# Kernel optimization log

Measured on AMD Instinct MI355X. Metric: run time of the kernel, lower is better.

Reference implementation:

```python
"""Two-layer hybrid decoder trunk (YOCO-style dual path).

Layer pattern (DEPTH=2): [A] short gated convolution layer, then [B] forgetting-attention layer.
Every layer: macaron pair of half-step SwiGLU FFNs around the token mixer, each sub-layer wrapped
in sandwich RMSNorm (pre-norm on the input, post-norm on the output, post-norm output added to the
residual; FFN halves added with weight 1/2).
The B layers do not project their own keys/values: one shared K, V and per-head forget-gate
cumulative log-decay are computed once from the residual stream after the last A layer
(including its second FFN) and reused by every B layer, which keeps only its own query/output-gate
and output projections.

Inputs: x (BATCH, SEQ, D_MODEL) float32 plus weights. Output: (BATCH, SEQ, D_MODEL).
"""
import math
import jax, jax.numpy as jnp
from jax import lax

D_MODEL = 1024
BATCH = 16
SEQ = 2048
DEPTH = 2

N_A = max(1, DEPTH // 2)
N_B = DEPTH - N_A
N_HEADS = 16
HEAD_DIM = D_MODEL // N_HEADS
D_FF = 2816
CONV_WIDTH = 3
Q_BLOCK = 128
RMS_EPS = 1e-6


def rms_norm(x, g):
    xf = x.astype(jnp.float32)
    y = xf * lax.rsqrt(jnp.mean(xf * xf, axis=-1, keepdims=True) + RMS_EPS)
    return (y * g.astype(jnp.float32)).astype(x.dtype)


def swiglu(x, w_in, w_out):
    gate, up = jnp.split(x @ w_in, 2, axis=-1)
    return (jax.nn.silu(gate) * up) @ w_out


def short_conv_mixer(x, w_in, conv_k, w_out):
    b_gate, c_gate, h = jnp.split(x @ w_in, 3, axis=-1)
    u = c_gate * h
    y = lax.conv_general_dilated(
        u, conv_k[:, None, :].astype(u.dtype),
        window_strides=(1,), padding=[(CONV_WIDTH - 1, 0)],
        dimension_numbers=("NWC", "WIO", "NWC"),
        feature_group_count=D_MODEL)
    return (b_gate * y) @ w_out


def shared_kv(x, kv_g, kv_w, forget_b):
    bsz, seq, _ = x.shape
    p = rms_norm(x, kv_g) @ kv_w
    k = p[..., :D_MODEL].reshape(bsz, seq, N_HEADS, HEAD_DIM).transpose(0, 2, 1, 3)
    v = p[..., D_MODEL:2 * D_MODEL].reshape(bsz, seq, N_HEADS, HEAD_DIM).transpose(0, 2, 1, 3)
    f_logit = (p[..., 2 * D_MODEL:] + forget_b).astype(jnp.float32)
    log_f = jax.nn.log_sigmoid(f_logit)
    c = jnp.cumsum(log_f, axis=1).transpose(0, 2, 1)
    return k, v, c


def forgetting_attention(x, k, v, c, w_qg, w_o):
    bsz, seq, _ = x.shape
    n_blk = seq // Q_BLOCK
    q, gate = jnp.split(x @ w_qg, 2, axis=-1)
    q = q.reshape(bsz, seq, N_HEADS, HEAD_DIM).transpose(0, 2, 1, 3)
    q_blocks = q.reshape(bsz, N_HEADS, n_blk, Q_BLOCK, HEAD_DIM).transpose(2, 0, 1, 3, 4)
    c_blocks = c.reshape(bsz, N_HEADS, n_blk, Q_BLOCK).transpose(2, 0, 1, 3)
    k_pos = jnp.arange(seq)
    scale = 1.0 / math.sqrt(HEAD_DIM)

    def attend_block(args):
        qb, cb, i = args
        s = jnp.einsum("bhqd,bhkd->bhqk", qb, k, preferred_element_type=jnp.float32) * scale
        s = s + cb[..., None] - c[:, :, None, :]
        q_pos = i * Q_BLOCK + jnp.arange(Q_BLOCK)
        s = jnp.where(k_pos[None, :] <= q_pos[:, None], s, -jnp.inf)
        p = jax.nn.softmax(s, axis=-1)
        return jnp.einsum("bhqk,bhkd->bhqd", p.astype(v.dtype), v)

    o = lax.map(attend_block, (q_blocks, c_blocks, jnp.arange(n_blk)))
    o = o.transpose(1, 0, 3, 2, 4).reshape(bsz, seq, D_MODEL)
    return (jax.nn.sigmoid(gate) * o) @ w_o


def setup_inputs(seed: int = 0) -> dict:
    key = jax.random.key(seed)
    ks = jax.random.split(key, 24)
    f32 = jnp.float32

    def w(k, shape, fan_in):
        return jax.random.normal(k, shape, f32) * fan_in ** -0.5

    def gain(k, shape):
        return 1.0 + 0.05 * jax.random.normal(k, shape, f32)

    return {
        "x": jax.random.normal(ks[0], (BATCH, SEQ, D_MODEL), f32),
        "ffn1_pre_g": gain(ks[1], (DEPTH, D_MODEL)),
        "ffn1_post_g": gain(ks[2], (DEPTH, D_MODEL)),
        "ffn1_w_in": w(ks[3], (DEPTH, D_MODEL, 2 * D_FF), D_MODEL),
        "ffn1_w_out": w(ks[4], (DEPTH, D_FF, D_MODEL), D_FF),
        "mix_pre_g": gain(ks[5], (DEPTH, D_MODEL)),
        "mix_post_g": gain(ks[6], (DEPTH, D_MODEL)),
        "ffn2_pre_g": gain(ks[7], (DEPTH, D_MODEL)),
        "ffn2_post_g": gain(ks[8], (DEPTH, D_MODEL)),
        "ffn2_w_in": w(ks[9], (DEPTH, D_MODEL, 2 * D_FF), D_MODEL),
        "ffn2_w_out": w(ks[10], (DEPTH, D_FF, D_MODEL), D_FF),
        "conv_w_in": w(ks[11], (N_A, D_MODEL, 3 * D_MODEL), D_MODEL),
        "conv_k": w(ks[12], (N_A, CONV_WIDTH, D_MODEL), CONV_WIDTH),
        "conv_w_out": w(ks[13], (N_A, D_MODEL, D_MODEL), D_MODEL),
        "kv_g": gain(ks[14], (D_MODEL,)),
        "kv_w": w(ks[15], (D_MODEL, 2 * D_MODEL + N_HEADS), D_MODEL),
        "forget_b": jax.random.uniform(ks[16], (N_HEADS,), f32, 1.0, 3.0),
        "attn_w_qg": w(ks[17], (N_B, D_MODEL, 2 * D_MODEL), D_MODEL),
        "attn_w_o": w(ks[18], (N_B, D_MODEL, D_MODEL), D_MODEL),
    }


def reference(x, ffn1_pre_g, ffn1_post_g, ffn1_w_in, ffn1_w_out, mix_pre_g, mix_post_g,
              ffn2_pre_g, ffn2_post_g, ffn2_w_in, ffn2_w_out, conv_w_in, conv_k, conv_w_out,
              kv_g, kv_w, forget_b, attn_w_qg, attn_w_o):
    k = v = c = None
    for l in range(DEPTH):
        if l == N_A:
            k, v, c = shared_kv(x, kv_g, kv_w, forget_b)
        h = swiglu(rms_norm(x, ffn1_pre_g[l]), ffn1_w_in[l], ffn1_w_out[l])
        x = x + 0.5 * rms_norm(h, ffn1_post_g[l])
        xn = rms_norm(x, mix_pre_g[l])
        if l < N_A:
            m = short_conv_mixer(xn, conv_w_in[l], conv_k[l], conv_w_out[l])
        else:
            j = l - N_A
            m = forgetting_attention(xn, k, v, c, attn_w_qg[j], attn_w_o[j])
        x = x + rms_norm(m, mix_post_g[l])
        h = swiglu(rms_norm(x, ffn2_pre_g[l]), ffn2_w_in[l], ffn2_w_out[l])
        x = x + 0.5 * rms_norm(h, ffn2_post_g[l])
    return x
```

## Files before the change

### kernel.hip

```cpp
#include <hip/hip_runtime.h>
#include <hip/hip_cooperative_groups.h>
#include <cstdio>
#include <cstdint>
namespace cg = cooperative_groups;
namespace pg8 {
#define PG8_LAS __attribute__((address_space(3)))
typedef unsigned short bf16_t;
typedef short bf16x8 __attribute__((ext_vector_type(8)));
typedef float f32x4 __attribute__((ext_vector_type(4)));
typedef unsigned u32x4 __attribute__((ext_vector_type(4)));
constexpr int BM = 256, BK = 64, HALF = 128, HTB = HALF * BK * 2  , STAGE_BYTES = 8 * HTB, NXCD = 8, WGM = 8;

__host__ __device__ __forceinline__ int lds_byte(int r, int c) { const int st = (r >> 4) * 2 + (c >> 5), rr = r & 15, cc = c & 31, ob = rr * 64 + cc * 2; return st * 1024 + (ob ^ (((ob >> 9) & 1) << 5)); }
__host__ __device__ __forceinline__ void stage_rc(int b, int& R, int& C) { const int st = b / 1024, sb = b % 1024, swz = sb ^ (((sb >> 9) & 1) << 5); R = (st >> 1) * 16 + swz / 64; C = (st & 1) * 32 + (swz % 64) / 2; }
__host__ __device__ __forceinline__ int perm32(int rho) { const int n = rho >> 4, i = rho & 15; return 8 * (i >> 2) + 4 * n + (i & 3); }

struct Unit { int pm, pn; };
struct Gemm { const bf16_t* A; const bf16_t* Bt; int M, N, K; };

struct StaticOrder {
    int nM, nN, nwg, G, c;
    __host__ __device__ void init(int M, int N, int G_, int c_) { nM = M / BM; nN = N / BM; nwg = nM * nN; G = G_; c = c_; }
    __host__ __device__ bool next(int i, Unit& u) const {
        const long L = (long)i * G + c; if (L >= nwg) return false;
// ... 81 lines not shown
            PG8_LDB(B0, 0, 0); PG8_SCHED; PG8_LDA(At, 0, 0); PG8_STAGE(PG8_SA(1, 1), a1 + hstep, voffA);
            PG8_WAIT_L(8); PG8_BAR; PG8_WAIT_L(0); PG8_MMA(0, 0, At, B0); PG8_BAR; PG8_SCHED;
            PG8_LDB(B1, 0, 1); PG8_STAGE(PG8_SB(0, 0), b2, voffB);
            PG8_BAR; PG8_WAIT_L(0); PG8_MMA(0, 1, At, B1); PG8_BAR;
            PG8_LDA(At, 0, 1); PG8_STAGE(PG8_SA(0, 0), a2, voffA);
            PG8_BAR; PG8_WAIT_L(0); PG8_MMA(1, 0, At, B0); PG8_BAR; PG8_SCHED;
            PG8_STAGE(PG8_SB(0, 1), b2 + hstep, voffB);
            PG8_WAIT_V(6); PG8_BAR; PG8_MMA(1, 1, At, B1); PG8_BAR;
            PG8_LDB(B0, 1, 0); PG8_SCHED; PG8_LDA(At, 1, 0); PG8_STAGE(PG8_SA(0, 1), a2 + hstep, voffA);
            PG8_WAIT_L(8); PG8_BAR; PG8_WAIT_L(0); PG8_MMA(0, 0, At, B0); PG8_BAR; PG8_SCHED;
            PG8_LDB(B1, 1, 1); PG8_STAGE(PG8_SB(1, 0), b3, voffB);
            PG8_BAR; PG8_WAIT_L(0); PG8_MMA(0, 1, At, B1); PG8_BAR;
            PG8_LDA(At, 1, 1); PG8_STAGE(PG8_SA(1, 0), a3, voffA);
            PG8_BAR; PG8_WAIT_L(0); PG8_MMA(1, 0, At, B0); PG8_BAR; PG8_SCHED;
            PG8_STAGE(PG8_SB(1, 1), b3 + hstep, voffB);
            PG8_WAIT_V(6); PG8_BAR; PG8_MMA(1, 1, At, B1); PG8_BAR;
            }
        }
        if constexpr (ALIGN_EPI) { if (wr == 0) PG8_BAR; }
        if constexpr (!Epi::AFTER_DRAIN) { E(acc, cur, wr, wc, fr, fq); S.done(cur); }
        if (!has_next) break;
#pragma unroll
        for (int a = 0; a < 2; ++a)
#pragma unroll
            for (int b = 0; b < 2; ++b)
#pragma unroll
                for (int m = 0; m < 4; ++m)
#pragma unroll
                    for (int n = 0; n < 2; ++n) acc[a][b][m][n] = (f32x4){0.f, 0.f, 0.f, 0.f};
        cur = nxt; cA = nA; cB = nB; ++ui;
        if constexpr (ALIGN_EPI) { if (wr == 1) PG8_BAR; }
    }
    PG8_WAIT_V(0);
    if constexpr (!ALIGN_EPI) { if (wr == 0) PG8_BAR; }
    PG8_BAR;
    if constexpr (Epi::AFTER_DRAIN) { E.fused(acc, cur, wr, wc, fr, fq, lds, wid, lane); S.done(cur); }
#undef PG8_SA
#undef PG8_SB
#undef PG8_STAGE
#undef PG8_LDA
#undef PG8_LDB
#undef PG8_MMA
#undef PG8_WAIT_V
#undef PG8_WAIT_L
#undef PG8_BAR
#undef PG8_SCHED
}
}
namespace pg8 {
enum { EM_PLAIN = 0, EM_SWIGLU = 1, EM_CONV = 2, EM_KV = 3, EM_QG = 4 };
struct EpiMulti {
    static constexpr bool PERM = true, AFTER_DRAIN = false;
    typedef __attribute__((address_space(1))) bf16_t* gbf; typedef __attribute__((address_space(1))) float* gf32;
    int mode; gbf O0; gbf O1; gf32 F; int ldc; float qscale;
    __device__ __forceinline__ static void st8(gbf p, f32x4 v0, f32x4 v1) { u32x4 w; w.x = cvt_pk_bf16(v0[0], v0[1]); w.y = cvt_pk_bf16(v0[2], v0[3]); w.z = cvt_pk_bf16(v1[0], v1[1]); w.w = cvt_pk_bf16(v1[2], v1[3]); *(__attribute__((address_space(1))) u32x4*)p = w; }
    __device__ __forceinline__ static f32x4 sigm(f32x4 g) { f32x4 r;
#pragma unroll
        for (int i = 0; i < 4; ++i) r[i] = __builtin_amdgcn_rcpf(1.0f + __builtin_amdgcn_exp2f(g[i] * -1.4426950408889634f)); return r; }
    __device__ __forceinline__ void operator()(const f32x4 (&acc)[2][2][4][2], const Unit& u, int wr, int wc, int fr, int fq) const {
        const int row0 = u.pm * BM + wr * 64 + fr, cl = wc * 32 + 8 * fq;
        if (mode == EM_PLAIN) {
#pragma unroll
            for (int ai = 0; ai < 2; ++ai)
#pragma unroll
                for (int m = 0; m < 4; ++m) { gbf rowp = O0 + (size_t)(row0 + ai * HALF + m * 16) * ldc + u.pn * BM + cl;
#pragma unroll
                    for (int bj = 0; bj < 2; ++bj) st8(rowp + bj * HALF, acc[ai][bj][m][0], acc[ai][bj][m][1]); }
        } else if (mode == EM_SWIGLU) {
#pragma unroll
            for (int ai = 0; ai < 2; ++ai)
#pragma unroll
                for (int m = 0; m < 4; ++m) { gbf rowp = O0 + (size_t)(row0 + ai * HALF + m * 16) * ldc + u.pn * HALF + cl;
                    const f32x4 g0 = acc[ai][0][m][0], g1 = acc[ai][0][m][1];
                    st8(rowp, g0 * sigm(g0) * acc[ai][1][m][0], g1 * sigm(g1) * acc[ai][1][m][1]); }
        } else if (mode == EM_CONV) {
            if (u.pn < 8) {
#pragma unroll
                for (int ai = 0; ai < 2; ++ai)
#pragma unroll
                    for (int m = 0; m < 4; ++m) { gbf rowp = O0 + (size_t)(row0 + ai * HALF + m * 16) * ldc + u.pn * HALF + cl;
                        st8(rowp, acc[ai][0][m][0] * acc[ai][1][m][0], acc[ai][0][m][1] * acc[ai][1][m][1]); }
            } else {
#pragma unroll
                for (int ai = 0; ai < 2; ++ai)
#pragma unroll
                    for (int m = 0; m < 4; ++m) { gbf rowp = O1 + (size_t)(row0 + ai * HALF + m * 16) * ldc + (u.pn - 8) * BM + cl;
#pragma unroll
                        for (int bj = 0; bj < 2; ++bj) st8(rowp + bj * HALF, acc[ai][bj][m][0], acc[ai][bj][m][1]); }
            }
        } else if (mode == EM_KV) {
            if (u.pn < 8) { gbf base = (u.pn < 4) ? O0 : O1; const int ct = (u.pn & 3) * BM + cl;
#pragma unroll
                for (int ai = 0; ai < 2; ++ai)
#pragma unroll
                    for (int m = 0; m < 4; ++m) { gbf rowp = base + (size_t)(row0 + ai * HALF + m * 16) * ldc + ct;
#pragma unroll
                        for (int bj = 0; bj < 2; ++bj) st8(rowp + bj * HALF, acc[ai][bj][m][0], acc[ai][bj][m][1]); }
            } else if (wc == 0 && fq < 2) {
#pragma unroll
                for (int ai = 0; ai < 2; ++ai)
#pragma unroll
                    for (int m = 0; m < 4; ++m) { gf32 fp = F + (size_t)(row0 + ai * HALF + m * 16) * 16 + 8 * fq;
                        *(__attribute__((address_space(1))) f32x4*)fp = acc[ai][0][m][0]; *(__attribute__((address_space(1))) f32x4*)(fp + 4) = acc[ai][0][m][1]; }
            }
        } else {
            const bool isq = u.pn < 4; gbf base = isq ? O0 : O1; const int ct = (u.pn & 3) * BM + cl;
#pragma unroll
            for (int ai = 0; ai < 2; ++ai)
#pragma unroll
                for (int m = 0; m < 4; ++m) { gbf rowp = base + (size_t)(row0 + ai * HALF + m * 16) * ldc + ct;
#pragma unroll
                    for (int bj = 0; bj < 2; ++bj) { f32x4 v0 = acc[ai][bj][m][0], v1 = acc[ai][bj][m][1];
                        if (isq) { v0 = v0 * qscale; v1 = v1 * qscale; } else { v0 = sigm(v0); v1 = sigm(v1); }
                        st8(rowp + bj * HALF, v0, v1); } }
        }
    }
};
}
#ifndef PG8_SP2
#define PG8_SP2 true
#endif
#include <hip/hip_bf16.h>
#include <cmath>
namespace attn_body {
using bf16=__hip_bfloat16;
using bf16x8=__attribute__((ext_vector_type(8)))short;
using s16x4=__attribute__((ext_vector_type(4)))short;
using f32x16=__attribute__((ext_vector_type(16)))float;
using u32x4=__attribute__((ext_vector_type(4)))unsigned;
using f32x4_t=__attribute__((ext_vector_type(4)))float;
constexpr int BATCH=16,NHEAD=16,SEQ=2048,D=64,DM=NHEAD*D;
constexpr int NW=8,QBLK=32,QB=QBLK*NW,KVBLK=64,NQB=SEQ/QB;
constexpr int ATTN_PITCH=DM, ATTN_UNIT_ROWS=QB;
__device__ __forceinline__ int crow(int r,int hi){return (r&3)+8*(r>>2)+4*hi;}
#define SBAR() __builtin_amdgcn_sched_barrier(0)
__device__ __forceinline__ void cmask(f32x16&p0,f32x16&p1,int jb,int qrel,int hi){
  const float NEG=-INFINITY; int kb=64*jb+4*hi;
  #pragma unroll
  for(int r=0;r<16;++r){int kv=kb+(r&3)+8*(r>>2); if(kv>qrel)p0[r]=NEG; if(kv+32>qrel)p1[r]=NEG;}
}

constexpr int NSLOT=3, SLOTB=8192;
constexpr int LDS_K=0, LDS_V=NSLOT*SLOTB, LDS_WS=2*NSLOT*SLOTB, LDS_OST=LDS_WS+NW*64*4, LDS_CT=LDS_OST+NW*4096, LDS_BYTES=LDS_CT+SEQ*4;
constexpr float C2=0.125f*1.4426950408889634f;
__device__ __forceinline__ void glds16(const void*gsrc,unsigned lds_dst){unsigned keep;
  asm volatile("s_mov_b32 %0, m0\n\ts_mov_b32 m0, %2\n\ts_nop 0\n\tglobal_load_lds_dwordx4 %1, off\n\ts_mov_b32 m0, %0":"=&s"(keep):"v"(gsrc),"s"(lds_dst):"memory");}
__device__ __forceinline__ float max3f(float a,float b,float c){float r;asm("v_max3_f32 %0, %1, %2, %3":"=v"(r):"v"(a),"v"(b),"v"(c));return r;}
__device__ __forceinline__ float max2f(float a,float b){float r;asm("v_max_f32_e32 %0, %1, %2":"=v"(r):"v"(a),"v"(b));return r;}
__device__ __forceinline__ float fadd_s(float a,float b){float r;asm("v_add_f32_e32 %0, %1, %2":"=v"(r):"v"(a),"v"(b));return r;}
__device__ __forceinline__ float fsub_s(float a,float b){float r;asm("v_sub_f32_e32 %0, %1, %2":"=v"(r):"v"(a),"v"(b));return r;}
typedef float f32x2_t __attribute__((ext_vector_type(2))); typedef __bf16 bf16x2_t __attribute__((ext_vector_type(2)));
__device__ __forceinline__ unsigned cvtpk_s(float lo,float hi){f32x2_t v={lo,hi};bf16x2_t b=__builtin_convertvector(v,bf16x2_t);return __builtin_bit_cast(unsigned,b);}
#define WAIT_BAR(N) asm volatile("s_waitcnt vmcnt(" #N ") lgkmcnt(0)\n\ts_barrier":::"memory")

__device__ __forceinline__ void qkt(f32x16&p0,f32x16&p1,const char*Kslot,const bf16x8*qr,int r32,int hi){
  const char*kb=Kslot+hi*1024+r32*16;
  #pragma unroll
  for(int d0=0;d0<4;++d0){
    const bf16x8 b0=*reinterpret_cast<const bf16x8*>(kb+d0*2048);
    const bf16x8 b1=*reinterpret_cast<const bf16x8*>(kb+d0*2048+512);
    p0=__builtin_amdgcn_mfma_f32_32x32x16_bf16(b0,qr[d0],p0,0,0,0);p1=__builtin_amdgcn_mfma_f32_32x32x16_bf16(b1,qr[d0],p1,0,0,0);}
}
typedef __attribute__((address_space(3))) const char* lds_cptr;
typedef short v4i16_t __attribute__((ext_vector_type(4)));
__device__ __forceinline__ void kload8(bf16x8*kf,lds_cptr kp){
// ... 170 lines not shown
      for(int d0=0;d0<2;++d0)stg[orow*64+d0*32+r32]=__float2bfloat16(o[d0][r]*rli[r]);}
    asm volatile("s_waitcnt lgkmcnt(0)":::"memory");
    const bf16*Gw=GT+(rowbase+q0+wid*QBLK)*DM+h*D;
    u32x4 gv[4];
    #pragma unroll
    for(int i=0;i<4;++i){const int row=i*8+(lane>>3),ch=lane&7; gv[i]=*(const u32x4*)(Gw+(long)row*DM+ch*8);}
    #pragma unroll
    for(int i=0;i<4;++i){const int row=i*8+(lane>>3),ch=lane&7; u32x4 v=*(const u32x4*)(stg+row*64+ch*8);
      #pragma unroll
      for(int e=0;e<4;++e){ const float o0=__uint_as_float(v[e]<<16)*__uint_as_float(gv[i][e]<<16), o1=__uint_as_float(v[e]&0xffff0000u)*__uint_as_float(gv[i][e]&0xffff0000u); v[e]=cvtpk_s(o0,o1); }
      ATTN_STORE16(Ow+(long)row*DM+ch*8,v);} }
  asm volatile("s_waitcnt lgkmcnt(0)\n\ts_barrier":::"memory");
  #undef CINIT
  #undef DMA_K
  #undef DMA_V
  #undef CMASK
  #undef START
  #undef RESC
  #undef ROT
}
constexpr int ATTN_LDS_BYTES=LDS_BYTES;
struct AttnTensors { const bf16* Q; const bf16* K; const bf16* V; bf16* O; const bf16* G; const float* C2; };
struct AttnUnit { int bh; int qb; };
struct StaticOrder {
  int vcu, G;
  __device__ __forceinline__ explicit StaticOrder(int grid,int block):vcu((grid%8==0)?(block%8)*(grid/8)+block/8:block),G(grid){}
  __device__ __forceinline__ bool next(int i,AttnUnit&u)const{ const int bh=vcu+(i>>3)*G; if(bh>=BATCH*NHEAD)return false; u.bh=bh; u.qb=7-(i&7); return true; }
  __device__ __forceinline__ void a_ready(const AttnUnit&)const{}
  __device__ __forceinline__ void done(const AttnUnit&)const{}
};
template<class Sched,int THRL=8> __device__ __forceinline__ void attn_phase(char*lds,const AttnTensors&T,const Sched&S,const int tid){
  AttnUnit u;
  for(int i=0;S.next(i,u);++i){ S.a_ready(u); attn_unit<THRL>(u.bh/NHEAD,u.bh%NHEAD,u.qb,T.Q,T.K,T.V,T.O,T.G,T.C2,(i&7)==0,lds,tid); S.done(u); }
}
#undef SBAR
#undef WAIT_BAR
}
constexpr int NWAVES = 8;
constexpr int BATCH = 16, SEQ = 2048, D = 1024, NH = 16, FF = 2816, FF2 = 2 * FF;
constexpr int M = BATCH * SEQ;
constexpr int NKV = 2304;
constexpr float RMS_EPS = 1e-6f;
static_assert(attn_body::BATCH == BATCH && attn_body::SEQ == SEQ && attn_body::DM == D, "attention body geometry");
constexpr size_t MiB = 1u << 20;
constexpr size_t WS_WFI = 2 * MiB;
constexpr size_t WS_WFO = 46 * MiB;
constexpr size_t WS_WCI = 68 * MiB;
constexpr size_t WS_WCO = 74 * MiB;
constexpr size_t WS_WKV = 76 * MiB;
constexpr size_t WS_WQG = 81 * MiB;
constexpr size_t WS_WO = 85 * MiB;
constexpr size_t WS_FL = 88 * MiB;
constexpr size_t WS_C2 = 90 * MiB;
constexpr size_t WS_XH = 96 * MiB;
constexpr size_t WS_R = 160 * MiB;
constexpr size_t WS_K = 352 * MiB, WS_V = 416 * MiB, WS_END = 480 * MiB;
static_assert(WS_WFI + 4 * (size_t)FF2 * D * 2 <= WS_WFO && WS_WFO + 4 * (size_t)D * FF * 2 <= WS_WCI && WS_WKV + (size_t)NKV * D * 2 <= WS_WQG && WS_R + (size_t)M * FF * 2 <= WS_K, "d_ws map");
constexpr int RING_BYTES = 131072, LDS_BYTES = 147456;
static_assert(attn_body::ATTN_LDS_BYTES <= RING_BYTES && pg8::STAGE_BYTES <= RING_BYTES, "LDS map");

#define GAS __attribute__((address_space(1)))
#define LAS __attribute__((address_space(3)))
typedef unsigned short bf16;
typedef unsigned v4u __attribute__((ext_vector_type(4)));
typedef unsigned v2u __attribute__((ext_vector_type(2)));
typedef float f32x4 __attribute__((ext_vector_type(4)));
#define LDS_WAIT() asm volatile("s_waitcnt lgkmcnt(0)" ::: "memory")
__device__ __forceinline__ unsigned f2bf(float f) { unsigned u = __builtin_bit_cast(unsigned, f); return (u + 0x7fffu + ((u >> 16) & 1u)) >> 16; }
__device__ __forceinline__ unsigned pk2(float lo, float hi) { return f2bf(lo) | (f2bf(hi) << 16); }
__device__ __forceinline__ float bflo(unsigned w) { return __uint_as_float(w << 16); }
__device__ __forceinline__ float bfhi(unsigned w) { return __uint_as_float(w & 0xffff0000u); }

struct Frame { LAS unsigned char* lds; int tid, lane, wave, vcu, G; };

__device__ __forceinline__ float wave_sum(float v) {
#pragma unroll
    for (int o = 1; o < 64; o <<= 1) v += __shfl_xor(v, o);
    return v;
}
enum { MAP_PLAIN = 0, MAP_SWIGLU = 1, MAP_CONV = 2 };
__device__ __forceinline__ int map_row(int mode, int n0) {
    if (mode == MAP_SWIGLU) { const int up = n0 >= FF ? 1 : 0, j = n0 - up * FF; return 256 * (j >> 7) + 128 * up + (j & 127); }
    if (mode == MAP_CONV) { if (n0 < D) return 2 * D + n0; const int hh = n0 >= 2 * D ? 1 : 0, j = n0 - D - hh * D; return 256 * (j >> 7) + 128 * hh + (j & 127); }
    return n0;
}
__device__ __forceinline__ void cvt_item(const float* W, int ldw, int K, int ncols, const float* gain, bf16* WT, int mode, LAS float* scr, int item, int lane) {
    const int nblk = ncols / 32, kb = item / nblk, nb = item % nblk, k0 = 64 * kb, n0 = 32 * nb;
#pragma unroll 8
    for (int i = 0; i < 32; ++i) { const int kk = 2 * i + (lane >> 5); scr[kk * 33 + (lane & 31)] = W[(size_t)(k0 + kk) * ldw + n0 + (lane & 31)]; }
    const int c = lane & 7, drow = map_row(mode, n0);
    f32x4 g0 = (f32x4){1.f, 1.f, 1.f, 1.f}, g1 = g0;
    if (gain) { g0 = *(const f32x4*)(gain + k0 + 8 * c); g1 = *(const f32x4*)(gain + k0 + 8 * c + 4); }
    LDS_WAIT(); asm volatile("" ::: "memory");
#pragma unroll
    for (int j = 0; j < 4; ++j) { const int n = (lane >> 3) + 8 * j; const LAS float* s = scr + (8 * c) * 33 + n;
        v4u o; o.x = pk2(s[0 * 33] * g0[0], s[1 * 33] * g0[1]); o.y = pk2(s[2 * 33] * g0[2], s[3 * 33] * g0[3]); o.z = pk2(s[4 * 33] * g1[0], s[5 * 33] * g1[1]); o.w = pk2(s[6 * 33] * g1[2], s[7 * 33] * g1[3]);
        *(GAS v4u*)(WT + (size_t)(drow + n) * K + k0 + 8 * c) = o; }
    LDS_WAIT(); asm volatile("" ::: "memory");
}
struct Ptrs {
    const float *x, *ffn1_pre_g, *ffn1_post_g, *ffn1_w_in, *ffn1_w_out, *mix_pre_g, *mix_post_g, *ffn2_pre_g, *ffn2_post_g, *ffn2_w_in, *ffn2_w_out,
                *conv_w_in, *conv_k, *conv_w_out, *kv_g, *kv_w, *forget_b, *attn_w_qg, *attn_w_o;
};
__device__ __forceinline__ void convert_weights(const Frame& F, const Ptrs& P, unsigned char* ws) {
    LAS float* scr = (LAS float*)(F.lds + F.wave * 16384);
    const int gw = F.vcu * NWAVES + F.wave, NGW = F.G * NWAVES;
    constexpr int I_FI = (D / 64) * (FF2 / 32), I_FO = (FF / 64) * (D / 32), I_CI = (D / 64) * (3 * D / 32), I_DD = (D / 64) * (D / 32), I_2D = (D / 64) * (2 * D / 32);
    constexpr int NITEMS = 4 * I_FI + 4 * I_FO + I_CI + I_DD + I_2D + I_2D + I_DD;
    for (int it = gw; it < NITEMS; it += NGW) {
        int r = it;
        if (r < 4 * I_FI) { const int i = r / I_FI, l = i >> 1, w2 = i & 1; r -= i * I_FI;
            cvt_item((w2 ? P.ffn2_w_in : P.ffn1_w_in) + (size_t)l * D * FF2, FF2, D, FF2, (w2 ? P.ffn2_pre_g : P.ffn1_pre_g) + l * D, (bf16*)(ws + WS_WFI) + (size_t)i * FF2 * D, MAP_SWIGLU, scr, r, F.lane); continue; }
        r -= 4 * I_FI;
        if (r < 4 * I_FO) { const int i = r / I_FO, l = i >> 1, w2 = i & 1; r -= i * I_FO;
            cvt_item((w2 ? P.ffn2_w_out : P.ffn1_w_out) + (size_t)l * FF * D, D, FF, D, nullptr, (bf16*)(ws + WS_WFO) + (size_t)i * D * FF, MAP_PLAIN, scr, r, F.lane); continue; }
        r -= 4 * I_FO;
        if (r < I_CI) { cvt_item(P.conv_w_in, 3 * D, D, 3 * D, P.mix_pre_g, (bf16*)(ws + WS_WCI), MAP_CONV, scr, r, F.lane); continue; } r -= I_CI;
        if (r < I_DD) { cvt_item(P.conv_w_out, D, D, D, nullptr, (bf16*)(ws + WS_WCO), MAP_PLAIN, scr, r, F.lane); continue; } r -= I_DD;
        if (r < I_2D) { cvt_item(P.kv_w, 2 * D + NH, D, 2 * D, P.kv_g, (bf16*)(ws + WS_WKV), MAP_PLAIN, scr, r, F.lane); continue; } r -= I_2D;
        if (r < I_2D) { cvt_item(P.attn_w_qg, 2 * D, D, 2 * D, P.mix_pre_g + D, (bf16*)(ws + WS_WQG), MAP_PLAIN, scr, r, F.lane); continue; } r -= I_2D;
        cvt_item(P.attn_w_o, D, D, D, nullptr, (bf16*)(ws + WS_WO), MAP_PLAIN, scr, r, F.lane);
    }
    bf16* wkv = (bf16*)(ws + WS_WKV);
    const int gt = F.vcu * (NWAVES * 64) + F.tid, NGT = F.G * NWAVES * 64;
    for (int e = gt; e < NH * D; e += NGT) { const int n = e / D, k = e % D; wkv[(size_t)(2 * D + n) * D + k] = (bf16)f2bf(P.kv_w[(size_t)k * (2 * D + NH) + 2 * D + n] * P.kv_g[k]); }
    unsigned* wz = (unsigned*)(wkv + (size_t)(2 * D + NH) * D);
    for (int e = gt; e < (NKV - 2 * D - NH) * D / 2; e += NGT) wz[e] = 0u;
}
__device__ __forceinline__ void thin_phase(const Frame& F, const float* xin, float* xout, const bf16* hb, const float* gpost, float w, bf16* xn, int flags) {
    constexpr int R = 4;
    const int gw = F.vcu * NWAVES + F.wave, NGW = F.G * NWAVES, lane = F.lane;
    const bool has_h = flags & 1, wr_xn = flags & 2, wr_x = flags & 4;
    f32x4 gp[4];
#pragma unroll
    for (int j = 0; j < 4; ++j) gp[j] = has_h ? *(const GAS f32x4*)(gpost + 4 * lane + 256 * j) * w : (f32x4){0.f, 0.f, 0.f, 0.f};
    for (long base = (long)gw * R; base < M; base += (long)NGW * R) {
        f32x4 xv[R][4]; v2u hv[R][4];
#pragma unroll
        for (int r = 0; r < R; ++r)
#pragma unroll
            for (int j = 0; j < 4; ++j) xv[r][j] = *(const GAS f32x4*)(xin + (size_t)(base + r) * D + 4 * lane + 256 * j);
        if (has_h) {
#pragma unroll
            for (int r = 0; r < R; ++r)
#pragma unroll
                for (int j = 0; j < 4; ++j) hv[r][j] = *(const GAS v2u*)(hb + (size_t)(base + r) * D + 4 * lane + 256 * j);
        }
#pragma unroll
        for (int r = 0; r < R; ++r) {
            if (has_h) {
                f32x4 h[4]; float ss = 0.f;
#pragma unroll
                for (int j = 0; j < 4; ++j) { h[j] = (f32x4){bflo(hv[r][j].x), bfhi(hv[r][j].x), bflo(hv[r][j].y), bfhi(hv[r][j].y)}; ss += (h[j].x * h[j].x + h[j].y * h[j].y) + (h[j].z * h[j].z + h[j].w * h[j].w); }
                const float rh = 1.0f / sqrtf(wave_sum(ss) * (1.0f / D) + RMS_EPS);
#pragma unroll
                for (int j = 0; j < 4; ++j) xv[r][j] += h[j] * rh * gp[j];
            }
            if (wr_x) {
#pragma unroll
                for (int j = 0; j < 4; ++j) *(GAS f32x4*)(xout + (size_t)(base + r) * D + 4 * lane + 256 * j) = xv[r][j];
            }
            if (wr_xn) {
                float s2 = 0.f;
#pragma unroll
                for (int j = 0; j < 4; ++j) s2 += (xv[r][j].x * xv[r][j].x + xv[r][j].y * xv[r][j].y) + (xv[r][j].z * xv[r][j].z + xv[r][j].w * xv[r][j].w);
                const float r2 = 1.0f / sqrtf(wave_sum(s2) * (1.0f / D) + RMS_EPS);
#pragma unroll
                for (int j = 0; j < 4; ++j) { v2u o; o.x = pk2(xv[r][j].x * r2, xv[r][j].y * r2); o.y = pk2(xv[r][j].z * r2, xv[r][j].w * r2); *(GAS v2u*)(xn + (size_t)(base + r) * D + 4 * lane + 256 * j) = o; }
            }
        }
    }
}
__device__ __forceinline__ void conv_phase(const Frame& F, const bf16* U, const bf16* Bg, const float* ck, bf16* Z) {
    constexpr int RB = 16;
    const int gw = F.vcu * NWAVES + F.wave, NGW = F.G * NWAVES, lane = F.lane;
    for (int it = gw; it < (M / RB) * 2; it += NGW) {
        const int r0 = (it >> 1) * RB, c0 = (it & 1) * 512 + lane * 8;
        float kw[3][8];
#pragma unroll
        for (int wq = 0; wq < 3; ++wq) { const f32x4 a = *(const f32x4*)(ck + wq * D + c0), b = *(const f32x4*)(ck + wq * D + c0 + 4);
            kw[wq][0] = a.x; kw[wq][1] = a.y; kw[wq][2] = a.z; kw[wq][3] = a.w; kw[wq][4] = b.x; kw[wq][5] = b.y; kw[wq][6] = b.z; kw[wq][7] = b.w; }
        const bool first = (r0 % SEQ) == 0;
        v4u u2 = (v4u){0u, 0u, 0u, 0u}, u1 = u2;
        if (!first) { u2 = *(const GAS v4u*)(U + (size_t)(r0 - 2) * D + c0); u1 = *(const GAS v4u*)(U + (size_t)(r0 - 1) * D + c0); }
#pragma unroll 4
        for (int r = 0; r < RB; ++r) {
            const v4u u0 = *(const GAS v4u*)(U + (size_t)(r0 + r) * D + c0), bg = *(const GAS v4u*)(Bg + (size_t)(r0 + r) * D + c0);
            v4u o;
#pragma unroll
            for (int e = 0; e < 4; ++e) {
                const float ylo = kw[0][2 * e] * bflo(u2[e]) + kw[1][2 * e] * bflo(u1[e]) + kw[2][2 * e] * bflo(u0[e]);
                const float yhi = kw[0][2 * e + 1] * bfhi(u2[e]) + kw[1][2 * e + 1] * bfhi(u1[e]) + kw[2][2 * e + 1] * bfhi(u0[e]);
                o[e] = pk2(ylo * bflo(bg[e]), yhi * bfhi(bg[e]));
            }
            *(GAS v4u*)(Z + (size_t)(r0 + r) * D + c0) = o;
            u2 = u1; u1 = u0;
        }
    }
}
__device__ __forceinline__ void cumsum_phase(const Frame& F, const float* FL, const float* fb, float* C2) {
    if (F.wave != 0) return;
    for (int bh = F.vcu; bh < BATCH * NH; bh += F.G) {
        const int b = bh / NH, h = bh % NH; const float bias = fb[h]; float carry = 0.f;
        for (int j = 0; j < SEQ / 64; ++j) {
            const int t = 64 * j + F.lane; const float xl = FL[((size_t)b * SEQ + t) * NH + h] + bias;
            float v = fminf(xl, 0.f) - log1pf(expf(-fabsf(xl)));
#pragma unroll
            for (int o = 1; o < 64; o <<= 1) { const float y = __shfl_up(v, o); if (F.lane >= o) v += y; }
            v += carry; C2[(size_t)bh * SEQ + t] = v * 1.4426950408889634f; carry = __shfl(v, 63);
        }
    }
}

struct Args { const float* in[19]; float* out; unsigned char* ws; };
__global__ void __launch_bounds__(NWAVES * 64, 2) yoco_fwd(Args args) {
    extern __shared__ __attribute__((aligned(16))) unsigned char lds[];
    cg::grid_group grid = cg::this_grid();
    Frame F;
    F.lds = (LAS unsigned char*)lds; F.tid = threadIdx.x; F.lane = F.tid & 63; F.wave = __builtin_amdgcn_readfirstlane(F.tid >> 6);
    F.G = gridDim.x; { const int bx = blockIdx.x; F.vcu = (F.G % 8 == 0) ? (bx % 8) * (F.G / 8) + bx / 8 : bx; }
    Ptrs P;
    P.x = args.in[0]; P.ffn1_pre_g = args.in[1]; P.ffn1_post_g = args.in[2]; P.ffn1_w_in = args.in[3]; P.ffn1_w_out = args.in[4]; P.mix_pre_g = args.in[5]; P.mix_post_g = args.in[6];
    P.ffn2_pre_g = args.in[7]; P.ffn2_post_g = args.in[8]; P.ffn2_w_in = args.in[9]; P.ffn2_w_out = args.in[10]; P.conv_w_in = args.in[11]; P.conv_k = args.in[12]; P.conv_w_out = args.in[13];
    P.kv_g = args.in[14]; P.kv_w = args.in[15]; P.forget_b = args.in[16]; P.attn_w_qg = args.in[17]; P.attn_w_o = args.in[18];
    float* out = args.out; unsigned char* ws = args.ws;
    bf16* const XH = (bf16*)(ws + WS_XH); bf16* const RH = (bf16*)(ws + WS_R);
    bf16* const Ub = RH; bf16* const Bgb = RH + (size_t)M * D; bf16* const Zb = RH + 2 * (size_t)M * D;
    bf16* const Qb = RH; bf16* const Gtb = RH + (size_t)M * D;
    bf16* const Kb = (bf16*)(ws + WS_K); bf16* const Vb = (bf16*)(ws + WS_V);
    bf16* const WFI = (bf16*)(ws + WS_WFI); bf16* const WFO = (bf16*)(ws + WS_WFO);
    float* const FL = (float*)(ws + WS_FL); float* const C2 = (float*)(ws + WS_C2);

    enum { K_GEMM = 0, K_THIN = 1, K_CONV = 2, K_ATT = 3 };
    constexpr int NPH = 21;
    struct PhaseDesc { unsigned long long p0, p1, p2, p3; int kind, mode, N, K, ldc, flags; float w; int sync; };
    LAS unsigned* const tabw = (LAS unsigned*)(F.lds + RING_BYTES + 1024);
#define TAB_PUT(i, d) do { LAS unsigned* t_ = tabw + 16 * (i); t_[0] = (unsigned)(d).p0; t_[1] = (unsigned)((d).p0 >> 32); t_[2] = (unsigned)(d).p1; t_[3] = (unsigned)((d).p1 >> 32); t_[4] = (unsigned)(d).p2; t_[5] = (unsigned)((d).p2 >> 32); \
        t_[6] = (unsigned)(d).p3; t_[7] = (unsigned)((d).p3 >> 32); t_[8] = (unsigned)(d).kind; t_[9] = (unsigned)(d).mode; t_[10] = (unsigned)(d).N; t_[11] = (unsigned)(d).K; t_[12] = (unsigned)(d).ldc; t_[13] = (unsigned)(d).flags; \
        t_[14] = __float_as_uint((d).w); t_[15] = (unsigned)(d).sync; } while (0)
    if (F.tid == 0) {
#define PD_GEMM(i, A_, B_, N_, K_, mode_, O0_, O1_, ldc_, sync_) do { PhaseDesc d; d.p0 = (unsigned long long)(A_); d.p1 = (unsigned long long)(B_); d.p2 = (unsigned long long)(O0_); d.p3 = (unsigned long long)(O1_); \
        d.kind = K_GEMM; d.mode = (mode_); d.N = (N_); d.K = (K_); d.ldc = (ldc_); d.flags = 0; d.w = 0.f; d.sync = (sync_); TAB_PUT(i, d); } while (0)
#define PD_THIN(i, xin_, g_, w_, flags_, cums_, sync_) do { PhaseDesc d; d.p0 = (unsigned long long)(xin_); d.p1 = (unsigned long long)(g_); d.p2 = 0; d.p3 = 0; \
        d.kind = K_THIN; d.mode = (cums_); d.N = 0; d.K = 0; d.ldc = 0; d.flags = (flags_); d.w = (w_); d.sync = (sync_); TAB_PUT(i, d); } while (0)
#define PD_OTHER(i, kind_) do { PhaseDesc d; d.p0 = 0; d.p1 = 0; d.p2 = 0; d.p3 = 0; d.kind = (kind_); d.mode = 0; d.N = 0; d.K = 0; d.ldc = 0; d.flags = 0; d.w = 0.f; d.sync = 1; TAB_PUT(i, d); } while (0)
#define PD_UP(i, j)   PD_GEMM(i, XH, WFI + (size_t)(j) * FF2 * D, FF2, D, pg8::EM_SWIGLU, RH, 0, FF, 1)
#define PD_DOWN(i, j) PD_GEMM(i, RH, WFO + (size_t)(j) * D * FF, D, FF, pg8::EM_PLAIN, XH, 0, D, 1)
        PD_UP(0, 0); PD_DOWN(1, 0);
        PD_THIN(2, P.x, P.ffn1_post_g, 0.5f, 7, 0, 1);
        PD_GEMM(3, XH, ws + WS_WCI, 3 * D, D, pg8::EM_CONV, Ub, Bgb, D, 1);
        PD_OTHER(4, K_CONV);
        PD_GEMM(5, Zb, ws + WS_WCO, D, D, pg8::EM_PLAIN, XH, 0, D, 1);
        PD_THIN(6, out, P.mix_post_g, 1.0f, 7, 0, 1);
        PD_UP(7, 1); PD_DOWN(8, 1);
        PD_THIN(9, out, P.ffn2_post_g, 0.5f, 7, 0, 1);
        PD_GEMM(10, XH, ws + WS_WKV, NKV, D, pg8::EM_KV, Kb, Vb, D, 0);
        PD_UP(11, 2); PD_DOWN(12, 2);
        PD_THIN(13, out, P.ffn1_post_g + D, 0.5f, 7, 1, 1);
        PD_GEMM(14, XH, ws + WS_WQG, 2 * D, D, pg8::EM_QG, Qb, Gtb, D, 1);
        PD_OTHER(15, K_ATT);
        PD_GEMM(16, Qb, ws + WS_WO, D, D, pg8::EM_PLAIN, XH, 0, D, 1);
        PD_THIN(17, out, P.mix_post_g + D, 1.0f, 7, 0, 1);
        PD_UP(18, 3); PD_DOWN(19, 3);
        PD_THIN(20, out, P.ffn2_post_g + D, 0.5f, 5, 0, 0);
#undef PD_GEMM
#undef PD_THIN
#undef PD_OTHER
#undef PD_UP
#undef PD_DOWN
    }
    convert_weights(F, P, ws);
    thin_phase(F, P.x, out, XH, nullptr, 0.f, XH, 2);
    const float* const conv_k = P.conv_k; const float* const forget_b = P.forget_b;
    grid.sync();
#define RFL(v) __builtin_amdgcn_readfirstlane((int)(v))
#define RFL64(v) (((unsigned long long)(unsigned)RFL((v) >> 32) << 32) | (unsigned long long)(unsigned)RFL((v) & 0xffffffffull))
    const int wave0 = F.wave, bx0 = (int)blockIdx.x, vcu0 = F.vcu;
    for (int ph = 0; ph < NPH; ++ph) {
        int tid, bx = bx0, vcu = vcu0; asm volatile("v_mbcnt_lo_u32_b32 %0, -1, 0\n\tv_mbcnt_hi_u32_b32 %0, -1, %0" : "=v"(tid)); asm volatile("" : "+s"(bx), "+s"(vcu));
        tid += wave0 * 64;
        F.tid = tid; F.lane = tid & 63; F.wave = __builtin_amdgcn_readfirstlane(tid >> 6); F.vcu = vcu;
        const LAS unsigned* const td = tabw + 16 * ph;
#define TD32(k) RFL(td[k])
#define TD64(k) (((unsigned long long)(unsigned)TD32((k) + 1) << 32) | (unsigned long long)(unsigned)TD32(k))
        const int kind = TD32(8);
        if (kind == K_GEMM) {
            pg8::Gemm g{(const bf16*)TD64(0), (const bf16*)TD64(2), M, TD32(10), TD32(11)};
            pg8::EpiMulti E{TD32(9), (pg8::EpiMulti::gbf)TD64(4), (pg8::EpiMulti::gbf)TD64(6), (pg8::EpiMulti::gf32)FL, TD32(12), attn_body::C2};
            pg8::StaticOrder S; S.init(g.M, g.N, F.G, bx);
            pg8::gemm_phase<pg8::EpiMulti, pg8::StaticOrder, true, true>(F.lds, g, S, E, tid);
        } else if (kind == K_THIN) {
            if (TD32(9)) cumsum_phase(F, FL, forget_b, C2);
            thin_phase(F, (const float*)TD64(0), out, XH, (const float*)TD64(2), __uint_as_float((unsigned)TD32(14)), XH, TD32(13));
        } else if (kind == K_CONV) {
            conv_phase(F, Ub, Bgb, conv_k, Zb);
        } else {
            const attn_body::AttnTensors AT{(const attn_body::bf16*)Qb, (const attn_body::bf16*)Kb, (const attn_body::bf16*)Vb, (attn_body::bf16*)Qb, (const attn_body::bf16*)Gtb, C2};
            const attn_body::StaticOrder S((int)F.G, bx);
            attn_body::attn_phase<attn_body::StaticOrder>((char*)lds, AT, S, tid);
        }
        asm volatile("" ::: "memory");
        if (TD32(15)) grid.sync();
    }
#undef TD32
#undef TD64
#undef RFL
#undef RFL64
}

extern "C" void kernel_launch(void* const* d_in, const int* in_sizes, int n_in, void* d_out, int out_size, void* d_ws, size_t ws_size, hipStream_t stream) {
    static int grid = 0;
    if (grid == 0) {
        if (n_in != 19 || in_sizes[0] != M * D || out_size != M * D || ws_size < WS_END) { fprintf(stderr, "kernel_launch: unexpected shapes (n_in %d, in0 %d, out %d, ws %zu); nothing launched\n", n_in, n_in > 0 ? in_sizes[0] : -1, out_size, ws_size); grid = -1; return; }
        int dev = 0, cus = 0, per_cu = 0;
        if (hipGetDevice(&dev) != hipSuccess || hipDeviceGetAttribute(&cus, hipDeviceAttributeMultiprocessorCount, dev) != hipSuccess) { fprintf(stderr, "kernel_launch: device query failed\n"); grid = -1; return; }
        if (hipFuncSetAttribute((const void*)yoco_fwd, hipFuncAttributeMaxDynamicSharedMemorySize, LDS_BYTES) != hipSuccess) { fprintf(stderr, "kernel_launch: hipFuncSetAttribute failed\n"); grid = -1; return; }
        if (hipOccupancyMaxActiveBlocksPerMultiprocessor(&per_cu, (const void*)yoco_fwd, NWAVES * 64, LDS_BYTES) != hipSuccess || per_cu < 1) { fprintf(stderr, "kernel_launch: occupancy query says %d blocks per CU\n", per_cu); per_cu = 1; }
        (void)hipGetLastError();
        grid = cus * per_cu;
    }
    if (grid < 0) return;
    Args a{};
    for (int i = 0; i < 19; ++i) a.in[i] = (const float*)d_in[i];
    a.out = (float*)d_out; a.ws = (unsigned char*)d_ws;
    void* kargs[] = {&a};
    const hipError_t e = hipLaunchCooperativeKernel((const void*)yoco_fwd, dim3(grid), dim3(NWAVES * 64), kargs, LDS_BYTES, stream);
    if (e != hipSuccess) fprintf(stderr, "kernel_launch: cooperative launch failed: %s (grid %d)\n", hipGetErrorString(e), grid);
}
```

Baseline: 3.722 ms.

## Keep residual in bf16 and defer RMSNorm row scale into GEMM epilogues

The fp32 residual stream is no longer written to and read from the output buffer between phases. The residual is stored in bf16 in the XH buffer and used directly as the next GEMM's A operand. The RMS reciprocal per row goes to a small RS array and is applied in the GEMM epilogues (SwiGLU, conv, KV, QG) by scaling the accumulators. Thin phases read the GEMM outputs from scratch areas (the output buffer or the K region) and only the last phase writes fp32. This cuts memory traffic in the thin phases, but the residual now accumulates in bf16 between layers, which adds rounding error.

```diff
diff --git a/kernel.hip b/kernel.hip
--- a/kernel.hip
+++ b/kernel.hip
@@ -157,13 +157,20 @@
 struct EpiMulti {
     static constexpr bool PERM = true, AFTER_DRAIN = false;
     typedef __attribute__((address_space(1))) bf16_t* gbf; typedef __attribute__((address_space(1))) float* gf32;
-    int mode; gbf O0; gbf O1; gf32 F; int ldc; float qscale;
+    int mode; gbf O0; gbf O1; gf32 F; int ldc; float qscale; const __attribute__((address_space(1))) float* rs;
     __device__ __forceinline__ static void st8(gbf p, f32x4 v0, f32x4 v1) { u32x4 w; w.x = cvt_pk_bf16(v0[0], v0[1]); w.y = cvt_pk_bf16(v0[2], v0[3]); w.z = cvt_pk_bf16(v1[0], v1[1]); w.w = cvt_pk_bf16(v1[2], v1[3]); *(__attribute__((address_space(1))) u32x4*)p = w; }
     __device__ __forceinline__ static f32x4 sigm(f32x4 g) { f32x4 r;
 #pragma unroll
         for (int i = 0; i < 4; ++i) r[i] = __builtin_amdgcn_rcpf(1.0f + __builtin_amdgcn_exp2f(g[i] * -1.4426950408889634f)); return r; }
     __device__ __forceinline__ void operator()(const f32x4 (&acc)[2][2][4][2], const Unit& u, int wr, int wc, int fr, int fq) const {
         const int row0 = u.pm * BM + wr * 64 + fr, cl = wc * 32 + 8 * fq;
+        float rv[2][4];
+        if (mode != EM_PLAIN) {
+#pragma unroll
+            for (int ai = 0; ai < 2; ++ai)
+#pragma unroll
+                for (int m = 0; m < 4; ++m) rv[ai][m] = rs[row0 + ai * HALF + m * 16];
+        }
         if (mode == EM_PLAIN) {
 #pragma unroll
             for (int ai = 0; ai < 2; ++ai)
@@ -176,37 +183,37 @@
             for (int ai = 0; ai < 2; ++ai)
 #pragma unroll
                 for (int m = 0; m < 4; ++m) { gbf rowp = O0 + (size_t)(row0 + ai * HALF + m * 16) * ldc + u.pn * HALF + cl;
-                    const f32x4 g0 = acc[ai][0][m][0], g1 = acc[ai][0][m][1];
-                    st8(rowp, g0 * sigm(g0) * acc[ai][1][m][0], g1 * sigm(g1) * acc[ai][1][m][1]); }
+                    const float r = rv[ai][m]; const f32x4 g0 = acc[ai][0][m][0] * r, g1 = acc[ai][0][m][1] * r;
+                    st8(rowp, g0 * sigm(g0) * (acc[ai][1][m][0] * r), g1 * sigm(g1) * (acc[ai][1][m][1] * r)); }
         } else if (mode == EM_CONV) {
             if (u.pn < 8) {
 #pragma unroll
                 for (int ai = 0; ai < 2; ++ai)
 #pragma unroll
                     for (int m = 0; m < 4; ++m) { gbf rowp = O0 + (size_t)(row0 + ai * HALF + m * 16) * ldc + u.pn * HALF + cl;
-                        st8(rowp, acc[ai][0][m][0] * acc[ai][1][m][0], acc[ai][0][m][1] * acc[ai][1][m][1]); }
+                        const float r2 = rv[ai][m] * rv[ai][m]; st8(rowp, acc[ai][0][m][0] * acc[ai][1][m][0] * r2, acc[ai][0][m][1] * acc[ai][1][m][1] * r2); }
             } else {
 #pragma unroll
                 for (int ai = 0; ai < 2; ++ai)
 #pragma unroll
-                    for (int m = 0; m < 4; ++m) { gbf rowp = O1 + (size_t)(row0 + ai * HALF + m * 16) * ldc + (u.pn - 8) * BM + cl;
-#pragma unroll
-                        for (int bj = 0; bj < 2; ++bj) st8(rowp + bj * HALF, acc[ai][bj][m][0], acc[ai][bj][m][1]); }
+                    for (int m = 0; m < 4; ++m) { gbf rowp = O1 + (size_t)(row0 + ai * HALF + m * 16) * ldc + (u.pn - 8) * BM + cl; const float r = rv[ai][m];
+#pragma unroll
+                        for (int bj = 0; bj < 2; ++bj) st8(rowp + bj * HALF, acc[ai][bj][m][0] * r, acc[ai][bj][m][1] * r); }
             }
         } else if (mode == EM_KV) {
             if (u.pn < 8) { gbf base = (u.pn < 4) ? O0 : O1; const int ct = (u.pn & 3) * BM + cl;
 #pragma unroll
                 for (int ai = 0; ai < 2; ++ai)
 #pragma unroll
-                    for (int m = 0; m < 4; ++m) { gbf rowp = base + (size_t)(row0 + ai * HALF + m * 16) * ldc + ct;
-#pragma unroll
-                        for (int bj = 0; bj < 2; ++bj) st8(rowp + bj * HALF, acc[ai][bj][m][0], acc[ai][bj][m][1]); }
+                    for (int m = 0; m < 4; ++m) { gbf rowp = base + (size_t)(row0 + ai * HALF + m * 16) * ldc + ct; const float r = rv[ai][m];
+#pragma unroll
+                        for (int bj = 0; bj < 2; ++bj) st8(rowp + bj * HALF, acc[ai][bj][m][0] * r, acc[ai][bj][m][1] * r); }
             } else if (wc == 0 && fq < 2) {
 #pragma unroll
                 for (int ai = 0; ai < 2; ++ai)
 #pragma unroll
                     for (int m = 0; m < 4; ++m) { gf32 fp = F + (size_t)(row0 + ai * HALF + m * 16) * 16 + 8 * fq;
-                        *(__attribute__((address_space(1))) f32x4*)fp = acc[ai][0][m][0]; *(__attribute__((address_space(1))) f32x4*)(fp + 4) = acc[ai][0][m][1]; }
+                        *(__attribute__((address_space(1))) f32x4*)fp = acc[ai][0][m][0] * rv[ai][m]; *(__attribute__((address_space(1))) f32x4*)(fp + 4) = acc[ai][0][m][1] * rv[ai][m]; }
             }
         } else {
             const bool isq = u.pn < 4; gbf base = isq ? O0 : O1; const int ct = (u.pn & 3) * BM + cl;
@@ -215,7 +222,7 @@
 #pragma unroll
                 for (int m = 0; m < 4; ++m) { gbf rowp = base + (size_t)(row0 + ai * HALF + m * 16) * ldc + ct;
 #pragma unroll
-                    for (int bj = 0; bj < 2; ++bj) { f32x4 v0 = acc[ai][bj][m][0], v1 = acc[ai][bj][m][1];
+                    for (int bj = 0; bj < 2; ++bj) { f32x4 v0 = acc[ai][bj][m][0] * rv[ai][m], v1 = acc[ai][bj][m][1] * rv[ai][m];
                         if (isq) { v0 = v0 * qscale; v1 = v1 * qscale; } else { v0 = sigm(v0); v1 = sigm(v1); }
                         st8(rowp + bj * HALF, v0, v1); } }
         }
@@ -492,6 +499,7 @@
 constexpr size_t WS_WO = 85 * MiB;
 constexpr size_t WS_FL = 88 * MiB;
 constexpr size_t WS_C2 = 90 * MiB;
+constexpr size_t WS_RS = 92 * MiB;
 constexpr size_t WS_XH = 96 * MiB;
 constexpr size_t WS_R = 160 * MiB;
 constexpr size_t WS_K = 352 * MiB, WS_V = 416 * MiB, WS_END = 480 * MiB;
@@ -567,19 +575,26 @@
     unsigned* wz = (unsigned*)(wkv + (size_t)(2 * D + NH) * D);
     for (int e = gt; e < (NKV - 2 * D - NH) * D / 2; e += NGT) wz[e] = 0u;
 }
-__device__ __forceinline__ void thin_phase(const Frame& F, const float* xin, float* xout, const bf16* hb, const float* gpost, float w, bf16* xn, int flags) {
+__device__ __forceinline__ void thin_phase(const Frame& F, const float* xin, bf16* X, const bf16* hb, const float* gpost, float w, float* rs, float* outf, int flags) {
     constexpr int R = 4;
     const int gw = F.vcu * NWAVES + F.wave, NGW = F.G * NWAVES, lane = F.lane;
-    const bool has_h = flags & 1, wr_xn = flags & 2, wr_x = flags & 4;
+    const bool has_h = flags & 1, src32 = flags & 2, fin = flags & 4;
     f32x4 gp[4];
 #pragma unroll
     for (int j = 0; j < 4; ++j) gp[j] = has_h ? *(const GAS f32x4*)(gpost + 4 * lane + 256 * j) * w : (f32x4){0.f, 0.f, 0.f, 0.f};
     for (long base = (long)gw * R; base < M; base += (long)NGW * R) {
         f32x4 xv[R][4]; v2u hv[R][4];
-#pragma unroll
-        for (int r = 0; r < R; ++r)
-#pragma unroll
-            for (int j = 0; j < 4; ++j) xv[r][j] = *(const GAS f32x4*)(xin + (size_t)(base + r) * D + 4 * lane + 256 * j);
+        if (src32) {
+#pragma unroll
+            for (int r = 0; r < R; ++r)
+#pragma unroll
+                for (int j = 0; j < 4; ++j) xv[r][j] = *(const GAS f32x4*)(xin + (size_t)(base + r) * D + 4 * lane + 256 * j);
+        } else {
+#pragma unroll
+            for (int r = 0; r < R; ++r)
+#pragma unroll
+                for (int j = 0; j < 4; ++j) { const v2u t = *(const GAS v2u*)(X + (size_t)(base + r) * D + 4 * lane + 256 * j); xv[r][j] = (f32x4){bflo(t.x), bfhi(t.x), bflo(t.y), bfhi(t.y)}; }
+        }
         if (has_h) {
 #pragma unroll
             for (int r = 0; r < R; ++r)
@@ -596,17 +611,17 @@
 #pragma unroll
                 for (int j = 0; j < 4; ++j) xv[r][j] += h[j] * rh * gp[j];
             }
-            if (wr_x) {
-#pragma unroll
-                for (int j = 0; j < 4; ++j) *(GAS f32x4*)(xout + (size_t)(base + r) * D + 4 * lane + 256 * j) = xv[r][j];
-            }
-            if (wr_xn) {
+            if (fin) {
+#pragma unroll
+                for (int j = 0; j < 4; ++j) *(GAS f32x4*)(outf + (size_t)(base + r) * D + 4 * lane + 256 * j) = xv[r][j];
+            } else {
                 float s2 = 0.f;
 #pragma unroll
                 for (int j = 0; j < 4; ++j) s2 += (xv[r][j].x * xv[r][j].x + xv[r][j].y * xv[r][j].y) + (xv[r][j].z * xv[r][j].z + xv[r][j].w * xv[r][j].w);
                 const float r2 = 1.0f / sqrtf(wave_sum(s2) * (1.0f / D) + RMS_EPS);
-#pragma unroll
-                for (int j = 0; j < 4; ++j) { v2u o; o.x = pk2(xv[r][j].x * r2, xv[r][j].y * r2); o.y = pk2(xv[r][j].z * r2, xv[r][j].w * r2); *(GAS v2u*)(xn + (size_t)(base + r) * D + 4 * lane + 256 * j) = o; }
+                if (lane == 0) rs[base + r] = r2;
+#pragma unroll
+                for (int j = 0; j < 4; ++j) { v2u o; o.x = pk2(xv[r][j].x, xv[r][j].y); o.y = pk2(xv[r][j].z, xv[r][j].w); *(GAS v2u*)(X + (size_t)(base + r) * D + 4 * lane + 256 * j) = o; }
             }
         }
     }
@@ -669,7 +684,8 @@
     bf16* const Qb = RH; bf16* const Gtb = RH + (size_t)M * D;
     bf16* const Kb = (bf16*)(ws + WS_K); bf16* const Vb = (bf16*)(ws + WS_V);
     bf16* const WFI = (bf16*)(ws + WS_WFI); bf16* const WFO = (bf16*)(ws + WS_WFO);
-    float* const FL = (float*)(ws + WS_FL); float* const C2 = (float*)(ws + WS_C2);
+    float* const FL = (float*)(ws + WS_FL); float* const C2 = (float*)(ws + WS_C2); float* const RS = (float*)(ws + WS_RS);
+    bf16* const HS = (bf16*)out;
 
     enum { K_GEMM = 0, K_THIN = 1, K_CONV = 2, K_ATT = 3 };
     constexpr int NPH = 21;
@@ -681,28 +697,28 @@
     if (F.tid == 0) {
 #define PD_GEMM(i, A_, B_, N_, K_, mode_, O0_, O1_, ldc_, sync_) do { PhaseDesc d; d.p0 = (unsigned long long)(A_); d.p1 = (unsigned long long)(B_); d.p2 = (unsigned long long)(O0_); d.p3 = (unsigned long long)(O1_); \
         d.kind = K_GEMM; d.mode = (mode_); d.N = (N_); d.K = (K_); d.ldc = (ldc_); d.flags = 0; d.w = 0.f; d.sync = (sync_); TAB_PUT(i, d); } while (0)
-#define PD_THIN(i, xin_, g_, w_, flags_, cums_, sync_) do { PhaseDesc d; d.p0 = (unsigned long long)(xin_); d.p1 = (unsigned long long)(g_); d.p2 = 0; d.p3 = 0; \
+#define PD_THIN(i, hs_, g_, w_, flags_, cums_, sync_) do { PhaseDesc d; d.p0 = (unsigned long long)(hs_); d.p1 = (unsigned long long)(g_); d.p2 = 0; d.p3 = 0; \
         d.kind = K_THIN; d.mode = (cums_); d.N = 0; d.K = 0; d.ldc = 0; d.flags = (flags_); d.w = (w_); d.sync = (sync_); TAB_PUT(i, d); } while (0)
 #define PD_OTHER(i, kind_) do { PhaseDesc d; d.p0 = 0; d.p1 = 0; d.p2 = 0; d.p3 = 0; d.kind = (kind_); d.mode = 0; d.N = 0; d.K = 0; d.ldc = 0; d.flags = 0; d.w = 0.f; d.sync = 1; TAB_PUT(i, d); } while (0)
 #define PD_UP(i, j)   PD_GEMM(i, XH, WFI + (size_t)(j) * FF2 * D, FF2, D, pg8::EM_SWIGLU, RH, 0, FF, 1)
-#define PD_DOWN(i, j) PD_GEMM(i, RH, WFO + (size_t)(j) * D * FF, D, FF, pg8::EM_PLAIN, XH, 0, D, 1)
-        PD_UP(0, 0); PD_DOWN(1, 0);
-        PD_THIN(2, P.x, P.ffn1_post_g, 0.5f, 7, 0, 1);
+#define PD_DOWN(i, j, hs) PD_GEMM(i, RH, WFO + (size_t)(j) * D * FF, D, FF, pg8::EM_PLAIN, hs, 0, D, 1)
+        PD_UP(0, 0); PD_DOWN(1, 0, HS);
+        PD_THIN(2, HS, P.ffn1_post_g, 0.5f, 1, 0, 1);
         PD_GEMM(3, XH, ws + WS_WCI, 3 * D, D, pg8::EM_CONV, Ub, Bgb, D, 1);
         PD_OTHER(4, K_CONV);
-        PD_GEMM(5, Zb, ws + WS_WCO, D, D, pg8::EM_PLAIN, XH, 0, D, 1);
-        PD_THIN(6, out, P.mix_post_g, 1.0f, 7, 0, 1);
-        PD_UP(7, 1); PD_DOWN(8, 1);
-        PD_THIN(9, out, P.ffn2_post_g, 0.5f, 7, 0, 1);
+        PD_GEMM(5, Zb, ws + WS_WCO, D, D, pg8::EM_PLAIN, HS, 0, D, 1);
+        PD_THIN(6, HS, P.mix_post_g, 1.0f, 1, 0, 1);
+        PD_UP(7, 1); PD_DOWN(8, 1, HS);
+        PD_THIN(9, HS, P.ffn2_post_g, 0.5f, 1, 0, 1);
         PD_GEMM(10, XH, ws + WS_WKV, NKV, D, pg8::EM_KV, Kb, Vb, D, 0);
-        PD_UP(11, 2); PD_DOWN(12, 2);
-        PD_THIN(13, out, P.ffn1_post_g + D, 0.5f, 7, 1, 1);
+        PD_UP(11, 2); PD_DOWN(12, 2, HS);
+        PD_THIN(13, HS, P.ffn1_post_g + D, 0.5f, 1, 1, 1);
         PD_GEMM(14, XH, ws + WS_WQG, 2 * D, D, pg8::EM_QG, Qb, Gtb, D, 1);
         PD_OTHER(15, K_ATT);
-        PD_GEMM(16, Qb, ws + WS_WO, D, D, pg8::EM_PLAIN, XH, 0, D, 1);
-        PD_THIN(17, out, P.mix_post_g + D, 1.0f, 7, 0, 1);
-        PD_UP(18, 3); PD_DOWN(19, 3);
-        PD_THIN(20, out, P.ffn2_post_g + D, 0.5f, 5, 0, 0);
+        PD_GEMM(16, Qb, ws + WS_WO, D, D, pg8::EM_PLAIN, HS, 0, D, 1);
+        PD_THIN(17, HS, P.mix_post_g + D, 1.0f, 1, 0, 1);
+        PD_UP(18, 3); PD_DOWN(19, 3, Kb);
+        PD_THIN(20, Kb, P.ffn2_post_g + D, 0.5f, 5, 0, 0);
 #undef PD_GEMM
 #undef PD_THIN
 #undef PD_OTHER
@@ -710,7 +726,7 @@
 #undef PD_DOWN
     }
     convert_weights(F, P, ws);
-    thin_phase(F, P.x, out, XH, nullptr, 0.f, XH, 2);
+    thin_phase(F, P.x, XH, nullptr, nullptr, 0.f, RS, nullptr, 2);
     const float* const conv_k = P.conv_k; const float* const forget_b = P.forget_b;
     grid.sync();
 #define RFL(v) __builtin_amdgcn_readfirstlane((int)(v))
@@ -726,12 +742,12 @@
         const int kind = TD32(8);
         if (kind == K_GEMM) {
             pg8::Gemm g{(const bf16*)TD64(0), (const bf16*)TD64(2), M, TD32(10), TD32(11)};
-            pg8::EpiMulti E{TD32(9), (pg8::EpiMulti::gbf)TD64(4), (pg8::EpiMulti::gbf)TD64(6), (pg8::EpiMulti::gf32)FL, TD32(12), attn_body::C2};
+            pg8::EpiMulti E{TD32(9), (pg8::EpiMulti::gbf)TD64(4), (pg8::EpiMulti::gbf)TD64(6), (pg8::EpiMulti::gf32)FL, TD32(12), attn_body::C2, (const GAS float*)RS};
             pg8::StaticOrder S; S.init(g.M, g.N, F.G, bx);
             pg8::gemm_phase<pg8::EpiMulti, pg8::StaticOrder, true, true>(F.lds, g, S, E, tid);
         } else if (kind == K_THIN) {
             if (TD32(9)) cumsum_phase(F, FL, forget_b, C2);
-            thin_phase(F, (const float*)TD64(0), out, XH, (const float*)TD64(2), __uint_as_float((unsigned)TD32(14)), XH, TD32(13));
+            thin_phase(F, nullptr, XH, (const bf16*)TD64(0), (const float*)TD64(2), __uint_as_float((unsigned)TD32(14)), RS, out, TD32(13));
         } else if (kind == K_CONV) {
             conv_phase(F, Ub, Bgb, conv_k, Zb);
         } else {
```

After: 3.639 ms. 1.02x faster.
